# Performance work log

Hardware: AMD Instinct MI355X
Metric: run time of the kernel (lower is better)

Reference implementation:

```python
"""Hybrid chunk-causal streaming encoder trunk, DEPTH layers, final RMSNorm.

Input  x: (BATCH, SEQ, D_MODEL) float32.  Output: (BATCH, SEQ, D_MODEL).
Even layers: parallel head groups of multi-head latent attention (MLA, low-rank
q / kv compression + decoupled rotary key, block-causal chunk mask) and
stick-breaking attention (no softmax, no positions, strictly causal), sharing one
combined input projection and one output projection (outputs concatenated).
Odd layers: chunked band attention (own chunk + 8 previous chunks) with a learned
per-head bias indexed by clipped relative distance.
Every layer: pre-RMSNorm -> mixer -> residual add, pre-RMSNorm -> SwiGLU -> residual add.
"""
import functools
import jax, jax.numpy as jnp
from jax import lax

D_MODEL = 1024
BATCH = 8
SEQ = 2048
DEPTH = 2

CHUNK = 64
Q_BLOCK = 128
MLA_HEADS = 8
MLA_NOPE = 64
MLA_ROPE = 32
MLA_V = 64
Q_LORA = 384
KV_LORA = 256
ROPE_THETA = 10000.0
SB_HEADS = 8
SB_DIM = 64
C_HEADS = 16
C_DIM = 64
LEFT_CHUNKS = 8
BAND = (LEFT_CHUNKS + 1) * CHUNK
REL_CLIP = 256
D_FF = -(-8 * D_MODEL // (3 * 256)) * 256
EVEN_IN = Q_LORA + KV_LORA + MLA_ROPE + 3 * SB_HEADS * SB_DIM
MIX_EVEN = MLA_HEADS * MLA_V + SB_HEADS * SB_DIM
MIX_ODD = C_HEADS * C_DIM
N_EVEN = (DEPTH + 1) // 2
N_ODD = DEPTH // 2
RMS_EPS = 1e-6


def rms_norm(x, g):
    x32 = x.astype(jnp.float32)
    y = x32 * lax.rsqrt(jnp.mean(x32 * x32, axis=-1, keepdims=True) + RMS_EPS)
    return (y * g.astype(jnp.float32)).astype(x.dtype)


def rope_tables(seq, dim):
    pos = jnp.arange(seq, dtype=jnp.float32)
    inv_freq = ROPE_THETA ** (-jnp.arange(0, dim, 2, dtype=jnp.float32) / dim)
    ang = pos[:, None] * inv_freq[None, :]
    return jnp.cos(ang), jnp.sin(ang)


def apply_rope(x, cos, sin):
    half = x.shape[-1] // 2
    c, s = cos.astype(x.dtype), sin.astype(x.dtype)
    x1, x2 = x[..., :half], x[..., half:]
    return jnp.concatenate([x1 * c - x2 * s, x2 * c + x1 * s], axis=-1)


def swiglu(u, w_gate, w_up, w_down):
    return (jax.nn.silu(u @ w_gate) * (u @ w_up)) @ w_down


def mla_stick_breaking_mixer(u, w_in, g_cq, w_uq, g_ckv, w_ukv, w_out):
    """Parallel head groups: MLA (8 heads) | stick-breaking (8 heads). u: (B,S,D)."""
    bsz, seq, _ = u.shape
    proj = u @ w_in
    o1 = Q_LORA
    o2 = o1 + KV_LORA
    o3 = o2 + MLA_ROPE
    nb = SB_HEADS * SB_DIM
    c_q, c_kv, k_r = proj[..., :o1], proj[..., o1:o2], proj[..., o2:o3]
    q_b = proj[..., o3:o3 + nb].reshape(bsz, seq, SB_HEADS, SB_DIM)
    k_b = proj[..., o3 + nb:o3 + 2 * nb].reshape(bsz, seq, SB_HEADS, SB_DIM)
    v_b = proj[..., o3 + 2 * nb:].reshape(bsz, seq, SB_HEADS, SB_DIM)

    cos, sin = rope_tables(seq, MLA_ROPE)
    q_a = (rms_norm(c_q, g_cq) @ w_uq).reshape(bsz, seq, MLA_HEADS, MLA_NOPE + MLA_ROPE)
    q_a = jnp.concatenate([q_a[..., :MLA_NOPE],
                           apply_rope(q_a[..., MLA_NOPE:], cos[:, None, :], sin[:, None, :])], axis=-1)
    kv = (rms_norm(c_kv, g_ckv) @ w_ukv).reshape(bsz, seq, MLA_HEADS, MLA_NOPE + MLA_V)
    k_rope = apply_rope(k_r, cos, sin)
    k_a = jnp.concatenate([kv[..., :MLA_NOPE],
                           jnp.broadcast_to(k_rope[:, :, None, :], (bsz, seq, MLA_HEADS, MLA_ROPE))], axis=-1)
    v_a = kv[..., MLA_NOPE:]
    scale_a = (MLA_NOPE + MLA_ROPE) ** -0.5
    scale_b = SB_DIM ** -0.5

    outs_a, outs_b = [], []
    for blk in range(seq // Q_BLOCK):
        t0 = blk * Q_BLOCK
        kend = t0 + Q_BLOCK
        t_pos = t0 + jnp.arange(Q_BLOCK)[:, None]
        s_pos = jnp.arange(kend)[None, :]
        s_a = jnp.einsum('bqhd,bkhd->bhqk', q_a[:, t0:kend], k_a[:, :kend]).astype(jnp.float32) * scale_a
        chunk_ok = (s_pos // CHUNK) <= (t_pos // CHUNK)
        p_a = jax.nn.softmax(jnp.where(chunk_ok, s_a, -jnp.inf), axis=-1)
        outs_a.append(jnp.einsum('bhqk,bkhd->bqhd', p_a.astype(v_a.dtype), v_a[:, :kend]))
        z = jnp.einsum('bqhd,bkhd->bhqk', q_b[:, t0:kend], k_b[:, :kend]).astype(jnp.float32) * scale_b
        before = s_pos < t_pos
        log_keep = jnp.where(before, jax.nn.log_sigmoid(-z), 0.0)
        log_between = lax.cumsum(log_keep, axis=3, reverse=True) - log_keep
        w_b = jnp.where(before, jnp.exp(jax.nn.log_sigmoid(z) + log_between), 0.0)
        outs_b.append(jnp.einsum('bhqk,bkhd->bqhd', w_b.astype(v_b.dtype), v_b[:, :kend]))

    o_a = jnp.concatenate(outs_a, axis=1).reshape(bsz, seq, MLA_HEADS * MLA_V)
    o_b = jnp.concatenate(outs_b, axis=1).reshape(bsz, seq, SB_HEADS * SB_DIM)
    return jnp.concatenate([o_a, o_b], axis=-1) @ w_out


def chunk_band_mixer(u, w_qkv, rel_bias, w_out):
    """Each chunk attends to itself and the previous LEFT_CHUNKS chunks. u: (B,S,D)."""
    bsz, seq, _ = u.shape
    n_chunks = seq // CHUNK
    qkv = (u @ w_qkv).reshape(bsz, n_chunks, CHUNK, 3, C_HEADS, C_DIM)
    q, k, v = qkv[:, :, :, 0], qkv[:, :, :, 1], qkv[:, :, :, 2]
    pad = ((0, 0), (LEFT_CHUNKS, 0), (0, 0), (0, 0), (0, 0))
    k_p = jnp.pad(k, pad)
    v_p = jnp.pad(v, pad)
    scores = jnp.concatenate(
        [jnp.einsum('bnqhd,bnkhd->bnhqk', q, k_p[:, i:i + n_chunks]) for i in range(LEFT_CHUNKS + 1)],
        axis=-1).astype(jnp.float32) * (C_DIM ** -0.5)
    q_in = jnp.arange(CHUNK)[:, None]
    j = jnp.arange(BAND)[None, :]
    rel = (LEFT_CHUNKS - j // CHUNK) * CHUNK + q_in - j % CHUNK
    bias = rel_bias[:, jnp.clip(rel, -REL_CLIP, REL_CLIP) + REL_CLIP]
    valid = (jnp.arange(n_chunks)[:, None] - LEFT_CHUNKS + j // CHUNK) >= 0
    scores = scores + bias.astype(jnp.float32)[None, None]
    p = jax.nn.softmax(jnp.where(valid[None, :, None, None, :], scores, -jnp.inf), axis=-1).astype(v.dtype)
    parts = [jnp.einsum('bnhqk,bnkhd->bnqhd', p[..., i * CHUNK:(i + 1) * CHUNK], v_p[:, i:i + n_chunks])
             for i in range(LEFT_CHUNKS + 1)]
    o = functools.reduce(jnp.add, parts)
    return o.reshape(bsz, seq, MIX_ODD) @ w_out


def setup_inputs(seed: int = 0) -> dict:
    key = jax.random.key(seed)
    ks = jax.random.split(key, 17)
    f32 = jnp.float32

    def nrm(k, shape, fan_in):
        return jax.random.normal(k, shape, f32) * (fan_in ** -0.5)

    def gain(k, shape):
        return 1.0 + 0.05 * jax.random.normal(k, shape, f32)

    return {
        "x": jax.random.normal(ks[0], (BATCH, SEQ, D_MODEL), f32),
        "ev_w_in": nrm(ks[1], (N_EVEN, D_MODEL, EVEN_IN), D_MODEL),
        "ev_g_cq": gain(ks[2], (N_EVEN, Q_LORA)),
        "ev_w_uq": nrm(ks[3], (N_EVEN, Q_LORA, MLA_HEADS * (MLA_NOPE + MLA_ROPE)), Q_LORA),
        "ev_g_ckv": gain(ks[4], (N_EVEN, KV_LORA)),
        "ev_w_ukv": nrm(ks[5], (N_EVEN, KV_LORA, MLA_HEADS * (MLA_NOPE + MLA_V)), KV_LORA),
        "ev_w_out": nrm(ks[6], (N_EVEN, MIX_EVEN, D_MODEL), MIX_EVEN),
        "od_w_qkv": nrm(ks[7], (N_ODD, D_MODEL, 3 * MIX_ODD), D_MODEL),
        "od_rel_bias": 0.1 * jax.random.normal(ks[8], (N_ODD, C_HEADS, 2 * REL_CLIP + 1), f32),
        "od_w_out": nrm(ks[9], (N_ODD, MIX_ODD, D_MODEL), MIX_ODD),
        "g_mix": gain(ks[10], (DEPTH, D_MODEL)),
        "g_ffn": gain(ks[11], (DEPTH, D_MODEL)),
        "w_gate": nrm(ks[12], (DEPTH, D_MODEL, D_FF), D_MODEL),
        "w_up": nrm(ks[13], (DEPTH, D_MODEL, D_FF), D_MODEL),
        "w_down": nrm(ks[14], (DEPTH, D_FF, D_MODEL), D_FF),
        "g_final": gain(ks[15], (D_MODEL,)),
    }


def reference(x, ev_w_in, ev_g_cq, ev_w_uq, ev_g_ckv, ev_w_ukv, ev_w_out,
              od_w_qkv, od_rel_bias, od_w_out, g_mix, g_ffn, w_gate, w_up, w_down, g_final):
    h = x
    for layer in range(DEPTH):
        u = rms_norm(h, g_mix[layer])
        if layer % 2 == 0:
            i = layer // 2
            h = h + mla_stick_breaking_mixer(u, ev_w_in[i], ev_g_cq[i], ev_w_uq[i],
                                             ev_g_ckv[i], ev_w_ukv[i], ev_w_out[i])
        else:
            i = layer // 2
            h = h + chunk_band_mixer(u, od_w_qkv[i], od_rel_bias[i], od_w_out[i])
        u = rms_norm(h, g_ffn[layer])
        h = h + swiglu(u, w_gate[layer], w_up[layer], w_down[layer])
    return rms_norm(h, g_final)
```

## Files before the change

### kernel.hip

```cpp
#include <hip/hip_runtime.h>
#include <hip/hip_cooperative_groups.h>
#include <cstdio>
#include <cstdint>
namespace cg = cooperative_groups;
#define REP_MLA 1
#define REP_SB 1
#define REP_BAND 1
#define REP_GU 1

#define LAS __attribute__((address_space(3)))
typedef unsigned short bf16_t;
typedef short bf16x8 __attribute__((ext_vector_type(8)));
typedef float f32x4 __attribute__((ext_vector_type(4)));
typedef float f32x2 __attribute__((ext_vector_type(2)));
typedef unsigned u32x4 __attribute__((ext_vector_type(4)));
typedef unsigned u32x2 __attribute__((ext_vector_type(2)));

constexpr int MTOK = 16384, SEQ = 2048, DM = 1024, DFF = 2816;
constexpr int NPROJ = 2208, NPROJ_P = 2304;
constexpr int C_CKV = 384, C_KR = 640, C_QB = 672, C_KB = 1184, C_VB = 1696;
constexpr int NQA = 768, NKVA = 1024, NQKV = 3072;
constexpr float RMS_EPS = 1e-6f;
constexpr float LOG2E = 1.4426950408889634f;
constexpr float QSCALE_A = 0.10206207261596577f * LOG2E;
constexpr float QSCALE_C = 0.125f * LOG2E;

constexpr size_t KiB = 1024, MiB = 1u << 20;
constexpr size_t WS_SSQ = 216 * MiB;
constexpr size_t WS_ROPE = 512 * KiB;
constexpr size_t WS_CTL = 768 * KiB, CTL_BYTES = 32 * KiB; constexpr int CW_PANEL = 4096;
constexpr size_t WS_WIN = 1 * MiB;
constexpr size_t WS_WUQ = WS_WIN + (size_t)NPROJ_P * DM * 2;
constexpr size_t WS_WUKV = WS_WUQ + (size_t)NQA * 384 * 2;
constexpr size_t WS_WO0 = WS_WUKV + (size_t)NKVA * 256 * 2;
constexpr size_t WS_WGU0 = WS_WO0 + (size_t)DM * DM * 2;
constexpr size_t WS_WD0 = WS_WGU0 + (size_t)2 * DFF * DM * 2;
constexpr size_t WS_WQKV = WS_WD0 + (size_t)DM * DFF * 2;
constexpr size_t WS_WO1 = WS_WQKV + (size_t)NQKV * DM * 2;
constexpr size_t WS_WGU1 = WS_WO1 + (size_t)DM * DM * 2;
constexpr size_t WS_WD1 = WS_WGU1 + (size_t)2 * DFF * DM * 2;
constexpr size_t WS_WEND = WS_WD1 + (size_t)DM * DFF * 2;
constexpr size_t WS_HB = 50 * MiB;
constexpr size_t WS_A = 82 * MiB;
constexpr size_t WS_ATT = 178 * MiB;
constexpr size_t WS_SSQP = 210 * MiB;
constexpr size_t WS_END = 218 * MiB;
static_assert(WS_WEND <= WS_HB, "weights fit");
constexpr size_t OUT_QA = 0, OUT_KVA = 24 * MiB;

constexpr int NTHREADS = 512;
constexpr int LDS_BYTES = 147456;

typedef __bf16 bf16x2_t __attribute__((ext_vector_type(2)));
__device__ __forceinline__ unsigned cvt_pk_bf16(float lo, float hi) { const f32x2 v = {lo, hi}; const bf16x2_t b = __builtin_convertvector(v, bf16x2_t); return __builtin_bit_cast(unsigned, b); }
__device__ __forceinline__ float bflo(unsigned w) { return __uint_as_float(w << 16); }
__device__ __forceinline__ float bfhi(unsigned w) { return __uint_as_float(w & 0xffff0000u); }
__device__ __forceinline__ void unpack8(const u32x4 w, float* f) {
    f[0] = bflo(w.x); f[1] = bfhi(w.x); f[2] = bflo(w.y); f[3] = bfhi(w.y); f[4] = bflo(w.z); f[5] = bfhi(w.z); f[6] = bflo(w.w); f[7] = bfhi(w.w);
}
__device__ __forceinline__ float wave_sum(float v) {
#pragma unroll
    for (int o = 1; o < 64; o <<= 1) v += __shfl_xor(v, o);
    return v;
}
__device__ __forceinline__ float dot4(const f32x4 a) { return (a[0] * a[0] + a[1] * a[1]) + (a[2] * a[2] + a[3] * a[3]); }

struct Unit { int pm, pn; };
typedef unsigned long long u64;
__device__ __forceinline__ u64 ssq_fix(float s) { const unsigned hi = (unsigned)s; const unsigned lo = (unsigned)((s - (float)hi) * 4294967296.0f); return ((u64)hi << 32) | (u64)lo; }
__device__ __forceinline__ float ssq_val(const u64 v) { return (float)(unsigned)(v >> 32) + (float)(unsigned)v * 2.3283064365386963e-10f; }
__device__ __forceinline__ float ssq_get(const u64* p, int row) { return ssq_val(p[row]); }
__device__ __forceinline__ void ssq_add(u64* p, int row, float s) { atomicAdd(p + row, ssq_fix(s)); }


template <int MODE> struct EpiScale {
    static constexpr bool PERM = false, AFTER_DRAIN = false;
    bf16_t* O; int ldc; const u64* ssq_in; float inv_n; u64* ssq_a; u64* ssq_b; const f32x2* rope;
    __device__ __forceinline__ void operator()(const f32x4 (&acc)[2][2][4][2], const Unit& u, int wr, int wc, int fr, int fq) const {
        const int cb0 = u.pn * 256 + wc * 32;
        u64 sv[2][4];
#pragma unroll
        for (int ai = 0; ai < 2; ++ai)
#pragma unroll
            for (int m = 0; m < 4; ++m) sv[ai][m] = ssq_in[u.pm * 256 + ai * 128 + wr * 64 + m * 16 + fr];
#pragma unroll
        for (int ai = 0; ai < 2; ++ai)
#pragma unroll
            for (int m = 0; m < 4; ++m) {
                const int row = u.pm * 256 + ai * 128 + wr * 64 + m * 16 + fr;
                const float r = rsqrtf(ssq_val(sv[ai][m]) * inv_n + RMS_EPS);
                const int pos = row & (SEQ - 1);
#pragma unroll
                for (int bj = 0; bj < 2; ++bj) {
                    const int cb = cb0 + 128 * bj;
                    float sc = r;
                    if (MODE == 1) sc *= QSCALE_A;
                    if (MODE == 3) { if (cb < 1024) sc *= QSCALE_C; }
                    f32x4 v0 = acc[ai][bj][m][0] * sc, v1 = acc[ai][bj][m][1] * sc;
                    bool ropeg = false;
                    if (MODE == 0) ropeg = (cb == C_KR);
                    if (MODE == 1) ropeg = ((cb % 96) == 64);
                    if (ropeg) {
#pragma unroll
                        for (int j = 0; j < 4; ++j) { const f32x2 cs = rope[pos * 16 + 4 * fq + j]; const float x1 = v0[j], x2 = v1[j]; v0[j] = x1 * cs.x - x2 * cs.y; v1[j] = x2 * cs.x + x1 * cs.y; }
                    }
                    if (MODE == 0) {
                        if (cb < C_KR) { float s = dot4(v0) + dot4(v1); s += __shfl_xor(s, 16); s += __shfl_xor(s, 32); if (fq == 0) ssq_add(cb < C_CKV ? ssq_a : ssq_b, row, s); }
                    }
                    bf16_t* p = O + (size_t)row * ldc + cb + 4 * fq;
                    u32x2 w0, w1; w0.x = cvt_pk_bf16(v0[0], v0[1]); w0.y = cvt_pk_bf16(v0[2], v0[3]); w1.x = cvt_pk_bf16(v1[0], v1[1]); w1.y = cvt_pk_bf16(v1[2], v1[3]);
                    *(u32x2*)p = w0; *(u32x2*)(p + 16) = w1;
                }
            }
    }
};

struct EpiResid {
    static constexpr bool PERM = false, AFTER_DRAIN = false;
    bf16_t* hb; u64* ssq;
    __device__ __forceinline__ void operator()(const f32x4 (&acc)[2][2][4][2], const Unit& u, int wr, int wc, int fr, int fq) const {
#pragma unroll
        for (int ai = 0; ai < 2; ++ai) {
            u32x2 b[4][2][2];
#pragma unroll
            for (int m = 0; m < 4; ++m)
#pragma unroll
                for (int bj = 0; bj < 2; ++bj)
#pragma unroll
                    for (int n = 0; n < 2; ++n) b[m][bj][n] = *(const u32x2*)(hb + (size_t)(u.pm * 256 + ai * 128 + wr * 64 + m * 16 + fr) * DM + u.pn * 256 + bj * 128 + wc * 32 + 16 * n + 4 * fq);
#pragma unroll
            for (int m = 0; m < 4; ++m) {
                const int row = u.pm * 256 + ai * 128 + wr * 64 + m * 16 + fr;
                float s = 0.f;
#pragma unroll
                for (int bj = 0; bj < 2; ++bj)
#pragma unroll
                    for (int n = 0; n < 2; ++n) {
                        const size_t off = (size_t)row * DM + u.pn * 256 + bj * 128 + wc * 32 + 16 * n + 4 * fq;
                        const f32x4 a = acc[ai][bj][m][n]; const u32x2 bb = b[m][bj][n];
                        f32x4 h; h[0] = bflo(bb.x) + a[0]; h[1] = bfhi(bb.x) + a[1]; h[2] = bflo(bb.y) + a[2]; h[3] = bfhi(bb.y) + a[3];
                        u32x2 w; w.x = cvt_pk_bf16(h[0], h[1]); w.y = cvt_pk_bf16(h[2], h[3]); *(u32x2*)(hb + off) = w;
                        s += dot4(h);
                    }
                s += __shfl_xor(s, 16); s += __shfl_xor(s, 32);
                if (fq == 0) ssq_add(ssq, row, s);
            }
            asm volatile("" ::: "memory");
        }
    }
};

struct EpiSwiglu {
    static constexpr bool PERM = true, AFTER_DRAIN = false;
    bf16_t* O; const u64* ssq_in;
    __device__ __forceinline__ void operator()(const f32x4 (&acc)[2][2][4][2], const Unit& u, int wr, int wc, int fr, int fq) const {
        u64 sv[2][4];
#pragma unroll
        for (int ai = 0; ai < 2; ++ai)
#pragma unroll
            for (int m = 0; m < 4; ++m) sv[ai][m] = ssq_in[u.pm * 256 + ai * 128 + wr * 64 + m * 16 + fr];
#pragma unroll
        for (int ai = 0; ai < 2; ++ai)
#pragma unroll
            for (int m = 0; m < 4; ++m) {
                const int row = u.pm * 256 + ai * 128 + wr * 64 + m * 16 + fr;
                const float r = rsqrtf(ssq_val(sv[ai][m]) * (1.0f / DM) + RMS_EPS);
                float a[8];
#pragma unroll
                for (int n = 0; n < 2; ++n)
#pragma unroll
                    for (int j = 0; j < 4; ++j) { const float g = acc[ai][0][m][n][j] * r, uu = acc[ai][1][m][n][j] * r; a[4 * n + j] = g * __builtin_amdgcn_rcpf(1.0f + __expf(-g)) * uu; }
                u32x4 w; w.x = cvt_pk_bf16(a[0], a[1]); w.y = cvt_pk_bf16(a[2], a[3]); w.z = cvt_pk_bf16(a[4], a[5]); w.w = cvt_pk_bf16(a[6], a[7]);
                *(u32x4*)(O + (size_t)row * DFF + u.pn * 128 + wc * 32 + 8 * fq) = w;
            }
    }
};

struct EpiFinal {
    static constexpr bool PERM = false, AFTER_DRAIN = true;
    const bf16_t* hb; u64* ssq; unsigned* cnt; const float* gfin; float* out;
    __device__ __forceinline__ void operator()(const f32x4 (&)[2][2][4][2], const Unit&, int, int, int, int) const {}
    __device__ __forceinline__ void fused(f32x4 (&acc)[2][2][4][2], const Unit& u, int wr, int wc, int fr, int fq, LAS unsigned char*, int, int) const {
#pragma unroll
        for (int ai = 0; ai < 2; ++ai) {
            u32x2 b[4][2][2];
#pragma unroll
            for (int m = 0; m < 4; ++m)
#pragma unroll
                for (int bj = 0; bj < 2; ++bj)
#pragma unroll
                    for (int n = 0; n < 2; ++n) b[m][bj][n] = *(const u32x2*)(hb + (size_t)(u.pm * 256 + ai * 128 + wr * 64 + m * 16 + fr) * DM + u.pn * 256 + bj * 128 + wc * 32 + 16 * n + 4 * fq);
#pragma unroll
            for (int m = 0; m < 4; ++m) {
                const int row = u.pm * 256 + ai * 128 + wr * 64 + m * 16 + fr;
                float s = 0.f;
#pragma unroll
                for (int bj = 0; bj < 2; ++bj)
#pragma unroll
                    for (int n = 0; n < 2; ++n) {
                        const f32x4 a = acc[ai][bj][m][n]; const u32x2 bb = b[m][bj][n];
                        f32x4 h; h[0] = bflo(bb.x) + a[0]; h[1] = bfhi(bb.x) + a[1]; h[2] = bflo(bb.y) + a[2]; h[3] = bfhi(bb.y) + a[3];
                        acc[ai][bj][m][n] = h; s += dot4(h);
                    }
                s += __shfl_xor(s, 16); s += __shfl_xor(s, 32);
                if (fq == 0) { const u64 prev = atomicAdd(ssq + row, ssq_fix(s)); asm volatile("" :: "v"(prev)); }
            }
            asm volatile("" ::: "memory");
        }
        asm volatile("s_waitcnt vmcnt(0)" ::: "memory");
        __syncthreads();
        if (threadIdx.x == 0) {
            unsigned* c = cnt + 16 * u.pm;
            __hip_atomic_fetch_add(c, 1u, __ATOMIC_RELEASE, __HIP_MEMORY_SCOPE_AGENT);
            unsigned sp = 0;
            while (__hip_atomic_load(c, __ATOMIC_RELAXED, __HIP_MEMORY_SCOPE_AGENT) < 4u) { __builtin_amdgcn_s_sleep(1); if (++sp > (1u << 22)) break; }
            __builtin_amdgcn_fence(__ATOMIC_ACQUIRE, "agent");
            asm volatile("s_waitcnt vmcnt(0)" ::: "memory");
        }
        __syncthreads();
        u64 sv[2][4];
#pragma unroll
        for (int ai = 0; ai < 2; ++ai)
#pragma unroll
            for (int m = 0; m < 4; ++m) sv[ai][m] = __hip_atomic_load(ssq + (u.pm * 256 + ai * 128 + wr * 64 + m * 16 + fr), __ATOMIC_RELAXED, __HIP_MEMORY_SCOPE_AGENT);
        f32x4 g4[2][2];
#pragma unroll
        for (int bj = 0; bj < 2; ++bj)
#pragma unroll
            for (int n = 0; n < 2; ++n) g4[bj][n] = *(const f32x4*)(gfin + u.pn * 256 + bj * 128 + wc * 32 + 16 * n + 4 * fq);
#pragma unroll
        for (int ai = 0; ai < 2; ++ai)
#pragma unroll
            for (int m = 0; m < 4; ++m) {
                const int row = u.pm * 256 + ai * 128 + wr * 64 + m * 16 + fr;
                const float r = rsqrtf(ssq_val(sv[ai][m]) * (1.0f / DM) + RMS_EPS);
#pragma unroll
                for (int bj = 0; bj < 2; ++bj)
#pragma unroll
                    for (int n = 0; n < 2; ++n) *(f32x4*)(out + (size_t)row * DM + u.pn * 256 + bj * 128 + wc * 32 + 16 * n + 4 * fq) = acc[ai][bj][m][n] * r * g4[bj][n];
            }
    }
};

__host__ __device__ __forceinline__ int perm32(int rho) { const int n = rho >> 4, i = rho & 15; return 8 * (i >> 2) + 4 * n + (i & 3); }
template <class Epi>
__device__ __forceinline__ void gemm_naive(const bf16_t* A, int lda, const bf16_t* Bt, int ldb, int nM, int nN, int K, const Epi& E) {
    constexpr bool PERM = Epi::PERM;
    const int tid = threadIdx.x, wid = tid >> 6, lane = tid & 63, wr = wid >> 2, wc = wid & 3, fr = lane & 15, fq = lane >> 4;
    for (int unit = blockIdx.x; unit < nM * nN; unit += gridDim.x) {
        Unit u; u.pm = unit / nN; u.pn = unit % nN;
        f32x4 acc[2][2][4][2];
#pragma unroll
        for (int a = 0; a < 2; ++a)
#pragma unroll
            for (int b = 0; b < 2; ++b)
#pragma unroll
                for (int m = 0; m < 4; ++m)
#pragma unroll
                    for (int n = 0; n < 2; ++n) acc[a][b][m][n] = (f32x4){0.f, 0.f, 0.f, 0.f};
        const bf16_t* Ab = A + (size_t)(u.pm * 256 + wr * 64 + fr) * lda + 8 * fq;
        const bf16_t* Bb = Bt + (size_t)(u.pn * 256 + wc * 32) * ldb + 8 * fq;
        const int br0 = PERM ? perm32(fr) : fr, br1 = PERM ? perm32(16 + fr) : 16 + fr;
        for (int k0 = 0; k0 < K; k0 += 32) {
            bf16x8 af[2][4], bq[2][2];
#pragma unroll
            for (int ai = 0; ai < 2; ++ai)
#pragma unroll
                for (int m = 0; m < 4; ++m) af[ai][m] = *(const bf16x8*)(Ab + (size_t)(ai * 128 + m * 16) * lda + k0);
#pragma unroll
            for (int bj = 0; bj < 2; ++bj) { bq[bj][0] = *(const bf16x8*)(Bb + (size_t)(bj * 128 + br0) * ldb + k0); bq[bj][1] = *(const bf16x8*)(Bb + (size_t)(bj * 128 + br1) * ldb + k0); }
#pragma unroll
            for (int ai = 0; ai < 2; ++ai)
#pragma unroll
                for (int bj = 0; bj < 2; ++bj)
#pragma unroll
                    for (int m = 0; m < 4; ++m)
#pragma unroll
                        for (int n = 0; n < 2; ++n) acc[ai][bj][m][n] = __builtin_amdgcn_mfma_f32_16x16x32_bf16(bq[bj][n], af[ai][m], acc[ai][bj][m][n], 0, 0, 0);
        }
        E(acc, u, wr, wc, fr, fq);
    }
}

#define PG8_LAS __attribute__((address_space(3)))
constexpr int BM = 256, BK = 64, HALF = 128, HTB = HALF * BK * 2  , STAGE_BYTES = 8 * HTB, NXCD = 8, WGM = 8;
__host__ __device__ __forceinline__ int lds_byte(int r, int c) { const int st = (r >> 4) * 2 + (c >> 5), rr = r & 15, cc = c & 31, ob = rr * 64 + cc * 2; return st * 1024 + (ob ^ (((ob >> 9) & 1) << 5)); }
__host__ __device__ __forceinline__ void stage_rc(int b, int& R, int& C) { const int st = b / 1024, sb = b % 1024, swz = sb ^ (((sb >> 9) & 1) << 5); R = (st >> 1) * 16 + swz / 64; C = (st & 1) * 32 + (swz % 64) / 2; }
struct Gemm { const bf16_t* A; const bf16_t* Bt; int M, N, K, lda, ldb; };
struct StaticOrder {
    int nM, nN, nwg, G, c;
    __host__ __device__ void init(int M, int N, int G_, int c_) { nM = M / BM; nN = N / BM; nwg = nM * nN; G = G_; c = c_; }
    __host__ __device__ bool next(int i, Unit& u) const {
// ... 271 lines not shown
                lrow += rs;
            } else {
                const bool need_mask = (64 * kt + 63 >= t0w);
                const int kvb = 64 * kt + 4 * hi;
                float gs[8], lkq0[16], lkq1[16];
#pragma unroll
                for (int g = 0; g < 8; ++g) {
                    float s4 = 0.f;
#pragma unroll
                    for (int c = 0; c < 4; ++c) {
                        const int r = 4 * (g & 3) + c;
                        const float z2 = ((g < 4) ? p0[r] : p1[r]) * (0.125f * LOG2E);
                        const float sp2 = fmaxf(z2, 0.f) + __builtin_amdgcn_logf(1.0f + __builtin_amdgcn_exp2f(-fabsf(z2)));
                        const bool valid = !need_mask || (kvb + 8 * g + c < trow);
                        const float lk = valid ? -sp2 : 0.f;
                        const float ls = valid ? (z2 - sp2) : -1e30f;
                        if (g < 4) { p0[r] = ls; } else { p1[r] = ls; }
                        s4 += lk;
                        if (g < 4) { lkq0[r] = lk; } else { lkq1[r] = lk; }
                    }
                    gs[g] = s4;
                }
                float run = 0.f, after[8];
#pragma unroll
                for (int g = 7; g >= 0; --g) { const float pg = __shfl_xor(gs[g], 32); after[g] = run + (hi == 0 ? pg : 0.f); run += gs[g] + pg; }
#pragma unroll
                for (int g = 0; g < 8; ++g) {
                    float suf = carry + after[g];
#pragma unroll
                    for (int c = 3; c >= 0; --c) {
                        const int r = 4 * (g & 3) + c;
                        if (g < 4) { p0[r] = __builtin_amdgcn_exp2f(p0[r] + suf); suf += lkq0[r]; } else { p1[r] = __builtin_amdgcn_exp2f(p1[r] + suf); suf += lkq1[r]; }
                    }
                }
                carry += run;
            }
            if (MODE == 1) {
#pragma unroll
                for (int jj = 0; jj < 4; ++jj) { va[jj] = *(const LAS bf16x8*)(Vt + l31 * AT_VSTR + 8 * hi + 16 * jj); vb[jj] = *(const LAS bf16x8*)(Vt + (32 + l31) * AT_VSTR + 8 * hi + 16 * jj); }
            }
            const bf16x8 pb0 = pack8(p0[0], p0[1], p0[2], p0[3], p0[4], p0[5], p0[6], p0[7]), pb1 = pack8(p0[8], p0[9], p0[10], p0[11], p0[12], p0[13], p0[14], p0[15]);
            const bf16x8 pb2 = pack8(p1[0], p1[1], p1[2], p1[3], p1[4], p1[5], p1[6], p1[7]), pb3 = pack8(p1[8], p1[9], p1[10], p1[11], p1[12], p1[13], p1[14], p1[15]);
            o0 = __builtin_amdgcn_mfma_f32_32x32x16_bf16(va[0], pb0, o0, 0, 0, 0); o1 = __builtin_amdgcn_mfma_f32_32x32x16_bf16(vb[0], pb0, o1, 0, 0, 0);
            o0 = __builtin_amdgcn_mfma_f32_32x32x16_bf16(va[1], pb1, o0, 0, 0, 0); o1 = __builtin_amdgcn_mfma_f32_32x32x16_bf16(vb[1], pb1, o1, 0, 0, 0);
            o0 = __builtin_amdgcn_mfma_f32_32x32x16_bf16(va[2], pb2, o0, 0, 0, 0); o1 = __builtin_amdgcn_mfma_f32_32x32x16_bf16(vb[2], pb2, o1, 0, 0, 0);
            o0 = __builtin_amdgcn_mfma_f32_32x32x16_bf16(va[3], pb3, o0, 0, 0, 0); o1 = __builtin_amdgcn_mfma_f32_32x32x16_bf16(vb[3], pb3, o1, 0, 0, 0);
            };
    bool brk = false;
#define AT_ITER(i, SL, SS) do { \
        const int kt_ = AT_KT(i); \
        AT_LOAD(AT_KT(((i) + 2 < nt) ? (i) + 2 : nt - 1), SL);        \
        if (AT_PART(kt_)) compute((i) & 1, kt_); \
        if ((i) + 1 < nt) AT_STORE(((i) + 1) & 1, SS); \
        if (MODE == 1) { const int done_ = __all(carry < -151.0f) ? 1 : 0; if (lane == 0) flags[((i) & 1) * 8 + wid] = done_; } \
        AT_BAR(); \
        if (MODE == 1) { int alld_ = 1; \
            _Pragma("unroll") for (int w8 = 0; w8 < 8; ++w8) alld_ &= flags[((i) & 1) * 8 + w8]; \
            if (alld_) brk = true; } } while (0)
    AT_LOAD(AT_KT(0), A);
    AT_LOAD(AT_KT(nt > 1 ? 1 : 0), B);
    if (MODE == 2) { ((LAS float*)(lds + AT_OFF_BIAS))[tid] = bz0 * LOG2E; if (tid == 0) ((LAS float*)(lds + AT_OFF_BIAS))[512] = bz1 * LOG2E;
        if (TWOH) { ((LAS float*)(lds + AT_OFF_H1 + AT_OFF_BIAS))[tid] = bz2 * LOG2E; if (tid == 0) ((LAS float*)(lds + AT_OFF_H1 + AT_OFF_BIAS))[512] = bz3 * LOG2E; } }
    AT_STORE(0, A);
    AT_BAR();
    for (int i = 0; i < nt; i += 2) {
        AT_ITER(i, A, B);
        if (brk || i + 1 >= nt) break;
        AT_ITER(i + 1, B, A);
        if (brk) break;
    }
    if (MODE == 1) { if (brk) AT_BAR(); }
#undef AT_ITER
#undef AT_PART
#undef AT_VT8
#undef AT_BAR
    float inv = 1.0f;
    if (MODE != 1) { const float lt = lrow + __shfl_xor(lrow, 32); inv = 1.0f / lt; }
    bf16_t* orow = Op + (size_t)trow * DM + 4 * hi;
#pragma unroll
    for (int g = 0; g < 4; ++g) {
        u32x2 w0, w1;
        w0.x = cvt_pk_bf16(o0[4 * g] * inv, o0[4 * g + 1] * inv); w0.y = cvt_pk_bf16(o0[4 * g + 2] * inv, o0[4 * g + 3] * inv);
        w1.x = cvt_pk_bf16(o1[4 * g] * inv, o1[4 * g + 1] * inv); w1.y = cvt_pk_bf16(o1[4 * g + 2] * inv, o1[4 * g + 3] * inv);
        *(u32x2*)(orow + 8 * g) = w0; *(u32x2*)(orow + 32 + 8 * g) = w1;
    }
#undef AT_KT
#undef AT_LOAD
#undef AT_STORE
}


#define XB_TMO      128
#define XB_XCNT(j)  (256  + 64 * (j))
#define XB_XSUB(j)  (1280 + 64 * (j))
#define XB_XGEN(j)  (2304 + 64 * (j))
#define XB_TOP      3328
#define XB_TOPGEN   3392
#define XCD_BAR_WORDS 3456
#define XB_SPIN_CAP (1u << 18)
__device__ __forceinline__ unsigned xb_ld(unsigned* p)              { return __hip_atomic_load(p, __ATOMIC_RELAXED, __HIP_MEMORY_SCOPE_AGENT); }
__device__ __forceinline__ unsigned xb_add(unsigned* p, unsigned v) { return __hip_atomic_fetch_add(p, v, __ATOMIC_RELAXED, __HIP_MEMORY_SCOPE_AGENT); }
__device__ __forceinline__ unsigned xb_xcc_id() { return (unsigned)__builtin_amdgcn_s_getreg((3 << 11) | 20) & 0xFu; }
#define XB_SPIN(cond, bar) do { unsigned _sp = 0; while (cond) { __builtin_amdgcn_s_sleep(1); \
    if ((++_sp & 255u) == 0u) { if (xb_ld(&(bar)[XB_TMO])) break; if (_sp > XB_SPIN_CAP) { atomicAdd(&(bar)[XB_TMO], 1u); break; } } } } while (0)
struct XcdBarrier { unsigned* bar; unsigned x; volatile LAS unsigned* st; };
__device__ __forceinline__ XcdBarrier xcd_barrier_post(unsigned* bar, volatile LAS unsigned* st) {
    XcdBarrier b; b.bar = bar; b.x = xb_xcc_id(); b.st = st;
    if (threadIdx.x == 0) (void)xb_add(&bar[XB_XCNT(b.x)], 1u);
    return b;
}
__device__ __forceinline__ void xcd_barrier_complete(unsigned* bar, unsigned x, unsigned& nloc, unsigned& nx) {
    const unsigned G = gridDim.x * gridDim.y * gridDim.z;
    unsigned sum, cnt, mine, sp = 0u;
    for (;;) {
        sum = 0u; cnt = 0u; mine = 0u;
#pragma unroll
        for (unsigned j = 0; j < 16; ++j) { const unsigned c = xb_ld(&bar[XB_XCNT(j)]); sum += c; cnt += (c > 0u) ? 1u : 0u; mine = (j == x) ? c : mine; }
        if (sum == G) break;
        __builtin_amdgcn_s_sleep(1);
        if ((++sp & 255u) == 0u) { if (xb_ld(&bar[XB_TMO])) break; if (sp > XB_SPIN_CAP) { atomicAdd(&bar[XB_TMO], 1u); break; } }
    }
    nloc = mine > 0u ? mine : 1u; nx = cnt > 0u ? cnt : 1u;
}
__device__ __forceinline__ void xcd_barrier(const XcdBarrier& b) {
    asm volatile("s_waitcnt vmcnt(0)" ::: "memory");
    __syncthreads();
    if (threadIdx.x == 0) {
        unsigned* bar = b.bar;
        __builtin_amdgcn_s_waitcnt(0);
        unsigned nloc = b.st[0], nx = b.st[1];
        if (nloc == 0u) { xcd_barrier_complete(bar, b.x, nloc, nx); b.st[0] = nloc; b.st[1] = nx; }
        const unsigned old = xb_add(&bar[XB_XSUB(b.x)], 1u);
        const unsigned gen = old / nloc;
        if (old + 1u == (gen + 1u) * nloc) {
            __builtin_amdgcn_fence(__ATOMIC_RELEASE, "agent");
            asm volatile("s_waitcnt vmcnt(0)" ::: "memory");
            const unsigned og = xb_add(&bar[XB_TOP], 1u);
// ... 154 lines not shown
    __syncthreads();
    const XcdBarrier xbar = xcd_barrier_post((unsigned*)(args.ws + WS_CTL), (volatile LAS unsigned*)((LAS unsigned char*)lds + LDS_BYTES - 64));
#define GRID_SYNC() xcd_barrier(xbar)
#endif
#ifdef USE_NAIVE_GEMM
#define GEMM(A, lda, Bt, ldb, M, N, K, E) gemm_naive(A, lda, Bt, ldb, (M) / 256, (N) / 256, K, E)
#else
#define GEMM(A, lda, Bt, ldb, M, N, K, E) gemm_fast((LAS unsigned char*)lds, A, lda, Bt, ldb, M, N, K, E)
#endif
    const int G = gridDim.x;
    const int vcu = (G % 8 == 0) ? (int)(blockIdx.x % 8) * (G / 8) + (int)(blockIdx.x / 8) : (int)blockIdx.x;
    LAS unsigned char* ldsp = (LAS unsigned char*)lds;
    unsigned char* ws = args.ws;
    const float* x = args.in[0];
    float* out = args.out;
    u64* ssq = (u64*)(ws + WS_SSQ);
    f32x2* rope = (f32x2*)(ws + WS_ROPE);
    bf16_t* Win = (bf16_t*)(ws + WS_WIN); bf16_t* Wuq = (bf16_t*)(ws + WS_WUQ); bf16_t* Wukv = (bf16_t*)(ws + WS_WUKV); bf16_t* Wo0 = (bf16_t*)(ws + WS_WO0);
    bf16_t* Wgu0 = (bf16_t*)(ws + WS_WGU0); bf16_t* Wd0 = (bf16_t*)(ws + WS_WD0); bf16_t* Wqkv = (bf16_t*)(ws + WS_WQKV); bf16_t* Wo1 = (bf16_t*)(ws + WS_WO1);
    bf16_t* Wgu1 = (bf16_t*)(ws + WS_WGU1); bf16_t* Wd1 = (bf16_t*)(ws + WS_WD1);
    bf16_t* HB = (bf16_t*)(ws + WS_HB); bf16_t* PROJ = (bf16_t*)(ws + WS_A); bf16_t* QKV = (bf16_t*)(ws + WS_A); bf16_t* ACT = (bf16_t*)(ws + WS_A); bf16_t* ATT = (bf16_t*)(ws + WS_ATT);
    bf16_t* QA = (bf16_t*)((unsigned char*)out + OUT_QA); bf16_t* KVA = (bf16_t*)((unsigned char*)out + OUT_KVA);

    {
        const int tid = threadIdx.x, lane = tid & 63, wave = __builtin_amdgcn_readfirstlane(tid >> 6);
        LAS float* scr = (LAS float*)((LAS unsigned char*)lds + wave * 16384);
        const int gw = blockIdx.x * 8 + wave, NGW = G * 8;
        const bool offload = (G == 256);
        for (int it = gw; it < (offload ? CV_R0 : CV_NITEMS); it += NGW) CONV_ITEM(it);
        for (int i = blockIdx.x * NTHREADS + tid; i < (NPROJ_P - NPROJ) * DM / 8; i += G * NTHREADS) ((u32x4*)(Win + (size_t)NPROJ * DM))[i] = (u32x4){0u, 0u, 0u, 0u};
        for (int i = blockIdx.x * NTHREADS + tid; i < 6 * MTOK; i += G * NTHREADS) ssq[MTOK + i] = 0ull;
        for (int i = blockIdx.x * NTHREADS + tid; i < SEQ * 16; i += G * NTHREADS) {
            const int pos = i >> 4, fi = i & 15;
            const float inv_freq = __builtin_amdgcn_exp2f(-(float)fi * (13.287712379549449f / 16.0f));
            const float ang = (float)pos * inv_freq;
            float tr = ang * 0.15915494309189535f; tr -= floorf(tr);
            rope[i] = (f32x2){__builtin_amdgcn_cosf(tr), __builtin_amdgcn_sinf(tr)};
        }
        for (int m = gw; m < MTOK; m += NGW) {
            const f32x4* xr = (const f32x4*)(x + (size_t)m * DM) + lane; f32x4 v[4]; float s = 0.f;
#pragma unroll
            for (int j = 0; j < 4; ++j) { v[j] = xr[64 * j]; s += dot4(v[j]); }
            s = wave_sum(s);
            if (lane == 0) ssq[m] = ssq_fix(s);
#pragma unroll
            for (int j = 0; j < 4; ++j) { u32x2 w; w.x = cvt_pk_bf16(v[j][0], v[j][1]); w.y = cvt_pk_bf16(v[j][2], v[j][3]); *((u32x2*)(HB + (size_t)m * DM) + lane + 64 * j) = w; }
        }
    }
    GRID_SYNC();
    { EpiScale<0> E{PROJ, NPROJ_P, ssq, 1.0f / DM, ssq + MTOK, ssq + 2 * MTOK, rope}; GEMM(HB, DM, Win, DM, MTOK, NPROJ_P, DM, E); }
    CONV_TAIL(64, CV_R0, CV_R1);
    GRID_SYNC();
    { EpiScale<1> E{QA, NQA, ssq + MTOK, 1.0f / 384, nullptr, nullptr, rope}; GEMM(PROJ, NPROJ_P, Wuq, 384, MTOK, NQA, 384, E); }
    { EpiScale<2> E{KVA, NKVA, ssq + 2 * MTOK, 1.0f / 256, nullptr, nullptr, rope}; GEMM(PROJ + C_CKV, NPROJ_P, Wukv, 256, MTOK, NKVA, 256, E); }
    GRID_SYNC();
#ifdef NAIVE_ATTN
    attn_mla_naive(QA, KVA, PROJ, ATT);
    attn_sb_naive(PROJ, ATT);
#else
    for (int u = vcu; u < 256; u += G) {
        const int bh = u >> 2, j = u & 3, b = bh >> 3, h = bh & 7;
        const size_t rb = (size_t)b * SEQ;
        for (int k = 0; k < 2 * REP_MLA; ++k) { const int qt = (k & 1) ? 7 - j : j;
            attn_unit<0>(ldsp, 256 * qt, QA + rb * NQA + h * 96, NQA, KVA + rb * NKVA + h * 128, NKVA, PROJ + rb * NPROJ_P + C_KR, NPROJ_P, KVA + rb * NKVA + h * 128 + 64, NKVA, ATT + rb * DM + h * 64, nullptr); }
    }
    for (int u = vcu; u < 256; u += G) {
        const int bhp = u >> 3, j = u & 7, b = bhp >> 2, hp = bhp & 3;
        const size_t rb = (size_t)b * SEQ;
        for (int k = 0; k < 2 * REP_SB; ++k) { const int qt = (k & 1) ? 15 - j : j;
            attn_unit<1, true>(ldsp, 128 * qt, PROJ + rb * NPROJ_P + C_QB + hp * 128, NPROJ_P, PROJ + rb * NPROJ_P + C_KB + hp * 128, NPROJ_P, nullptr, 0, PROJ + rb * NPROJ_P + C_VB + hp * 128, NPROJ_P, ATT + rb * DM + 512 + hp * 128, nullptr); }
    }
#endif
    GRID_SYNC();
    { EpiResid E{HB, ssq + 3 * MTOK}; GEMM(ATT, DM, Wo0, DM, MTOK, DM, DM, E); }
    GRID_SYNC();
    for (int rep = 0; rep < REP_GU; ++rep) { EpiSwiglu E{ACT, ssq + 3 * MTOK}; GEMM(HB, DM, Wgu0, DM, MTOK, 2 * DFF, DM, E); }
    CONV_TAIL(128, CV_R1, CV_NITEMS);
    GRID_SYNC();
    { EpiResid E{HB, ssq + 4 * MTOK}; GEMM(ACT, DFF, Wd0, DFF, MTOK, DM, DFF, E); }
    GRID_SYNC();
    { EpiScale<3> E{QKV, NQKV, ssq + 4 * MTOK, 1.0f / DM, nullptr, nullptr, rope}; GEMM(HB, DM, Wqkv, DM, MTOK, NQKV, DM, E); }
    GRID_SYNC();
#ifdef NAIVE_ATTN
    attn_band_naive(QKV, args.in[8], ATT);
#else
    for (int u = vcu; u < 256; u += G) {
        const int bhp = u >> 2, j = u & 3, b = bhp >> 3, hp = bhp & 7;
        const size_t rb = (size_t)b * SEQ;
        for (int k = 0; k < 4 * REP_BAND; ++k) { const int kk = k & 3; const int qt = (kk == 0) ? j : (kk == 1) ? 7 - j : (kk == 2) ? 8 + j : 15 - j;
            attn_unit<2, true>(ldsp, 128 * qt, QKV + rb * NQKV + hp * 128, NQKV, QKV + rb * NQKV + 1024 + hp * 128, NQKV, nullptr, 0, QKV + rb * NQKV + 2048 + hp * 128, NQKV, ATT + rb * DM + hp * 128, args.in[8] + (2 * hp) * 513); }
    }
#endif
    GRID_SYNC();
    { EpiResid E{HB, ssq + 5 * MTOK}; GEMM(ATT, DM, Wo1, DM, MTOK, DM, DM, E); }
    GRID_SYNC();
    { EpiSwiglu E{ACT, ssq + 5 * MTOK}; GEMM(HB, DM, Wgu1, DM, MTOK, 2 * DFF, DM, E); }
    GRID_SYNC();
    if (G == 256) {
        EpiFinal E{HB, ssq + 6 * MTOK, (unsigned*)(args.ws + WS_CTL) + CW_PANEL, args.in[15], out};
        gemm_fast((LAS unsigned char*)lds, ACT, DFF, Wd1, DFF, MTOK, DM, DFF, E);
        return;
    }
    { EpiResid E{HB, ssq + 6 * MTOK}; GEMM(ACT, DFF, Wd1, DFF, MTOK, DM, DFF, E); }
    GRID_SYNC();
    {
        const int tid = threadIdx.x, lane = tid & 63, wave = __builtin_amdgcn_readfirstlane(tid >> 6); (void)tid;
        const int gw = blockIdx.x * 8 + wave, NGW = G * 8;
        const f32x4* gf = (const f32x4*)args.in[15] + lane;
        for (int m = gw; m < MTOK; m += NGW) {
            const float r = rsqrtf(ssq_get(ssq + 6 * MTOK, m) * (1.0f / DM) + RMS_EPS);
            f32x4* p = (f32x4*)(out + (size_t)m * DM) + lane; const u32x2* hp = (const u32x2*)(HB + (size_t)m * DM) + lane;
#pragma unroll
            for (int j = 0; j < 4; ++j) { const u32x2 hv = hp[64 * j]; const f32x4 g4 = gf[64 * j]; f32x4 o; o[0] = bflo(hv.x) * r * g4[0]; o[1] = bfhi(hv.x) * r * g4[1]; o[2] = bflo(hv.y) * r * g4[2]; o[3] = bfhi(hv.y) * r * g4[3]; p[64 * j] = o; }
        }
    }
}

extern "C" void kernel_launch(void* const* d_in, const int* in_sizes, int n_in, void* d_out, int out_size, void* d_ws, size_t ws_size, hipStream_t stream) {
    static int grid = 0;
    if (grid == 0) {
        int dev = 0, cus = 0, per_cu = 0;
        hipGetDevice(&dev);
        hipDeviceGetAttribute(&cus, hipDeviceAttributeMultiprocessorCount, dev);
        hipFuncSetAttribute((const void*)fwd_megakernel, hipFuncAttributeMaxDynamicSharedMemorySize, LDS_BYTES);
        hipOccupancyMaxActiveBlocksPerMultiprocessor(&per_cu, (const void*)fwd_megakernel, NTHREADS, LDS_BYTES);
        if (per_cu < 1) per_cu = 1;
        if (per_cu > 1) per_cu = 1;
        grid = cus * per_cu;
        if (n_in != 16 || out_size != MTOK * DM || ws_size < WS_END) { fprintf(stderr, "kernel_launch: unexpected shapes n_in %d out %d ws %zu\n", n_in, out_size, ws_size); }
    }
    Args a{};
    for (int i = 0; i < 16; ++i) a.in[i] = (const float*)d_in[i];
    a.out = (float*)d_out; a.ws = (unsigned char*)d_ws;
    hipMemsetAsync((char*)d_ws + WS_CTL, 0, CTL_BYTES, stream);
// ... 5 lines not shown
```

Before: 1.069 ms.

## Permute GEMM epilogue columns for 16-byte stores and widen attention output writes

Switches every GEMM epilogue to the permuted-column mode (PERM=true), so each lane writes 8 contiguous bf16 values with one 16-byte store instead of two 8-byte stores. Residual loads, the final-norm path and RoPE are adjusted to match: RoPE now pairs values across lanes with a shuffle. The attention output is packed through lane shuffles into 16-byte stores. It also loosens the stick-breaking early-exit threshold from -151 to -128, which can skip more work but may change numerics slightly.

After: 1.020 ms. -4.6%, faster.

```diff
diff --git a/kernel.hip b/kernel.hip
--- a/kernel.hip
+++ b/kernel.hip
@@ -74,7 +74,7 @@
 
 
 template <int MODE> struct EpiScale {
-    static constexpr bool PERM = false, AFTER_DRAIN = false;
+    static constexpr bool PERM = true, AFTER_DRAIN = false;
     bf16_t* O; int ldc; const u64* ssq_in; float inv_n; u64* ssq_a; u64* ssq_b; const f32x2* rope;
     __device__ __forceinline__ void operator()(const f32x4 (&acc)[2][2][4][2], const Unit& u, int wr, int wc, int fr, int fq) const {
         const int cb0 = u.pn * 256 + wc * 32;
@@ -95,53 +95,82 @@
                     const int cb = cb0 + 128 * bj;
                     float sc = r;
                     if (MODE == 1) sc *= QSCALE_A;
-                    if (MODE == 3) { if (cb < 1024) sc *= QSCALE_C; }
                     f32x4 v0 = acc[ai][bj][m][0] * sc, v1 = acc[ai][bj][m][1] * sc;
                     bool ropeg = false;
                     if (MODE == 0) ropeg = (cb == C_KR);
                     if (MODE == 1) ropeg = ((cb % 96) == 64);
                     if (ropeg) {
-#pragma unroll
-                        for (int j = 0; j < 4; ++j) { const f32x2 cs = rope[pos * 16 + 4 * fq + j]; const float x1 = v0[j], x2 = v1[j]; v0[j] = x1 * cs.x - x2 * cs.y; v1[j] = x2 * cs.x + x1 * cs.y; }
+                        const float sgn = (fq < 2) ? -1.0f : 1.0f;
+                        const f32x2* rp = rope + pos * 16 + 8 * (fq & 1);
+#pragma unroll
+                        for (int j = 0; j < 4; ++j) {
+                            const float o0 = __shfl_xor(v0[j], 32), o1 = __shfl_xor(v1[j], 32); const f32x2 c0 = rp[j], c1 = rp[4 + j];
+                            v0[j] = v0[j] * c0.x + sgn * o0 * c0.y; v1[j] = v1[j] * c1.x + sgn * o1 * c1.y;
+                        }
                     }
                     if (MODE == 0) {
                         if (cb < C_KR) { float s = dot4(v0) + dot4(v1); s += __shfl_xor(s, 16); s += __shfl_xor(s, 32); if (fq == 0) ssq_add(cb < C_CKV ? ssq_a : ssq_b, row, s); }
                     }
-                    bf16_t* p = O + (size_t)row * ldc + cb + 4 * fq;
-                    u32x2 w0, w1; w0.x = cvt_pk_bf16(v0[0], v0[1]); w0.y = cvt_pk_bf16(v0[2], v0[3]); w1.x = cvt_pk_bf16(v1[0], v1[1]); w1.y = cvt_pk_bf16(v1[2], v1[3]);
-                    *(u32x2*)p = w0; *(u32x2*)(p + 16) = w1;
+                    u32x4 w; w.x = cvt_pk_bf16(v0[0], v0[1]); w.y = cvt_pk_bf16(v0[2], v0[3]); w.z = cvt_pk_bf16(v1[0], v1[1]); w.w = cvt_pk_bf16(v1[2], v1[3]);
+                    *(u32x4*)(O + (size_t)row * ldc + cb + 8 * fq) = w;
                 }
             }
     }
 };
 
+template <int MODE> struct EpiScaleP {
+    static constexpr bool PERM = true, AFTER_DRAIN = false;
+    bf16_t* O; int ldc; const u64* ssq_in; float inv_n;
+    __device__ __forceinline__ void operator()(const f32x4 (&acc)[2][2][4][2], const Unit& u, int wr, int wc, int fr, int fq) const {
+        const int cb0 = u.pn * 256 + wc * 32;
+        u64 sv[2][4];
+#pragma unroll
+        for (int ai = 0; ai < 2; ++ai)
+#pragma unroll
+            for (int m = 0; m < 4; ++m) sv[ai][m] = ssq_in[u.pm * 256 + ai * 128 + wr * 64 + m * 16 + fr];
+#pragma unroll
+        for (int ai = 0; ai < 2; ++ai)
+#pragma unroll
+            for (int m = 0; m < 4; ++m) {
+                const int row = u.pm * 256 + ai * 128 + wr * 64 + m * 16 + fr;
+                const float r = rsqrtf(ssq_val(sv[ai][m]) * inv_n + RMS_EPS);
+#pragma unroll
+                for (int bj = 0; bj < 2; ++bj) {
+                    const int cb = cb0 + 128 * bj;
+                    float sc = r;
+                    if (MODE == 3) { if (cb < 1024) sc *= QSCALE_C; }
+                    const f32x4 v0 = acc[ai][bj][m][0] * sc, v1 = acc[ai][bj][m][1] * sc;
+                    u32x4 w; w.x = cvt_pk_bf16(v0[0], v0[1]); w.y = cvt_pk_bf16(v0[2], v0[3]); w.z = cvt_pk_bf16(v1[0], v1[1]); w.w = cvt_pk_bf16(v1[2], v1[3]);
+                    *(u32x4*)(O + (size_t)row * ldc + cb + 8 * fq) = w;
+                }
+            }
+    }
+};
+
 struct EpiResid {
-    static constexpr bool PERM = false, AFTER_DRAIN = false;
+    static constexpr bool PERM = true, AFTER_DRAIN = false;
     bf16_t* hb; u64* ssq;
     __device__ __forceinline__ void operator()(const f32x4 (&acc)[2][2][4][2], const Unit& u, int wr, int wc, int fr, int fq) const {
 #pragma unroll
         for (int ai = 0; ai < 2; ++ai) {
-            u32x2 b[4][2][2];
+            u32x4 b[4][2];
 #pragma unroll
             for (int m = 0; m < 4; ++m)
 #pragma unroll
-                for (int bj = 0; bj < 2; ++bj)
-#pragma unroll
-                    for (int n = 0; n < 2; ++n) b[m][bj][n] = *(const u32x2*)(hb + (size_t)(u.pm * 256 + ai * 128 + wr * 64 + m * 16 + fr) * DM + u.pn * 256 + bj * 128 + wc * 32 + 16 * n + 4 * fq);
+                for (int bj = 0; bj < 2; ++bj) b[m][bj] = *(const u32x4*)(hb + (size_t)(u.pm * 256 + ai * 128 + wr * 64 + m * 16 + fr) * DM + u.pn * 256 + bj * 128 + wc * 32 + 8 * fq);
 #pragma unroll
             for (int m = 0; m < 4; ++m) {
                 const int row = u.pm * 256 + ai * 128 + wr * 64 + m * 16 + fr;
                 float s = 0.f;
 #pragma unroll
-                for (int bj = 0; bj < 2; ++bj)
-#pragma unroll
-                    for (int n = 0; n < 2; ++n) {
-                        const size_t off = (size_t)row * DM + u.pn * 256 + bj * 128 + wc * 32 + 16 * n + 4 * fq;
-                        const f32x4 a = acc[ai][bj][m][n]; const u32x2 bb = b[m][bj][n];
-                        f32x4 h; h[0] = bflo(bb.x) + a[0]; h[1] = bfhi(bb.x) + a[1]; h[2] = bflo(bb.y) + a[2]; h[3] = bfhi(bb.y) + a[3];
-                        u32x2 w; w.x = cvt_pk_bf16(h[0], h[1]); w.y = cvt_pk_bf16(h[2], h[3]); *(u32x2*)(hb + off) = w;
-                        s += dot4(h);
-                    }
+                for (int bj = 0; bj < 2; ++bj) {
+                    const f32x4 a0 = acc[ai][bj][m][0], a1 = acc[ai][bj][m][1]; const u32x4 bb = b[m][bj];
+                    f32x4 h0, h1; h0[0] = bflo(bb.x) + a0[0]; h0[1] = bfhi(bb.x) + a0[1]; h0[2] = bflo(bb.y) + a0[2]; h0[3] = bfhi(bb.y) + a0[3];
+                    h1[0] = bflo(bb.z) + a1[0]; h1[1] = bfhi(bb.z) + a1[1]; h1[2] = bflo(bb.w) + a1[2]; h1[3] = bfhi(bb.w) + a1[3];
+                    u32x4 w; w.x = cvt_pk_bf16(h0[0], h0[1]); w.y = cvt_pk_bf16(h0[2], h0[3]); w.z = cvt_pk_bf16(h1[0], h1[1]); w.w = cvt_pk_bf16(h1[2], h1[3]);
+                    *(u32x4*)(hb + (size_t)row * DM + u.pn * 256 + bj * 128 + wc * 32 + 8 * fq) = w;
+                    s += dot4(h0) + dot4(h1);
+                }
                 s += __shfl_xor(s, 16); s += __shfl_xor(s, 32);
                 if (fq == 0) ssq_add(ssq, row, s);
             }
@@ -177,31 +206,28 @@
 };
 
 struct EpiFinal {
-    static constexpr bool PERM = false, AFTER_DRAIN = true;
+    static constexpr bool PERM = true, AFTER_DRAIN = true;
     const bf16_t* hb; u64* ssq; unsigned* cnt; const float* gfin; float* out;
     __device__ __forceinline__ void operator()(const f32x4 (&)[2][2][4][2], const Unit&, int, int, int, int) const {}
     __device__ __forceinline__ void fused(f32x4 (&acc)[2][2][4][2], const Unit& u, int wr, int wc, int fr, int fq, LAS unsigned char*, int, int) const {
 #pragma unroll
         for (int ai = 0; ai < 2; ++ai) {
-            u32x2 b[4][2][2];
+            u32x4 b[4][2];
 #pragma unroll
             for (int m = 0; m < 4; ++m)
 #pragma unroll
-                for (int bj = 0; bj < 2; ++bj)
-#pragma unroll
-                    for (int n = 0; n < 2; ++n) b[m][bj][n] = *(const u32x2*)(hb + (size_t)(u.pm * 256 + ai * 128 + wr * 64 + m * 16 + fr) * DM + u.pn * 256 + bj * 128 + wc * 32 + 16 * n + 4 * fq);
+                for (int bj = 0; bj < 2; ++bj) b[m][bj] = *(const u32x4*)(hb + (size_t)(u.pm * 256 + ai * 128 + wr * 64 + m * 16 + fr) * DM + u.pn * 256 + bj * 128 + wc * 32 + 8 * fq);
 #pragma unroll
             for (int m = 0; m < 4; ++m) {
                 const int row = u.pm * 256 + ai * 128 + wr * 64 + m * 16 + fr;
                 float s = 0.f;
 #pragma unroll
-                for (int bj = 0; bj < 2; ++bj)
-#pragma unroll
-                    for (int n = 0; n < 2; ++n) {
-                        const f32x4 a = acc[ai][bj][m][n]; const u32x2 bb = b[m][bj][n];
-                        f32x4 h; h[0] = bflo(bb.x) + a[0]; h[1] = bfhi(bb.x) + a[1]; h[2] = bflo(bb.y) + a[2]; h[3] = bfhi(bb.y) + a[3];
-                        acc[ai][bj][m][n] = h; s += dot4(h);
-                    }
+                for (int bj = 0; bj < 2; ++bj) {
+                    const f32x4 a0 = acc[ai][bj][m][0], a1 = acc[ai][bj][m][1]; const u32x4 bb = b[m][bj];
+                    f32x4 h0, h1; h0[0] = bflo(bb.x) + a0[0]; h0[1] = bfhi(bb.x) + a0[1]; h0[2] = bflo(bb.y) + a0[2]; h0[3] = bfhi(bb.y) + a0[3];
+                    h1[0] = bflo(bb.z) + a1[0]; h1[1] = bfhi(bb.z) + a1[1]; h1[2] = bflo(bb.w) + a1[2]; h1[3] = bfhi(bb.w) + a1[3];
+                    acc[ai][bj][m][0] = h0; acc[ai][bj][m][1] = h1; s += dot4(h0) + dot4(h1);
+                }
                 s += __shfl_xor(s, 16); s += __shfl_xor(s, 32);
                 if (fq == 0) { const u64 prev = atomicAdd(ssq + row, ssq_fix(s)); asm volatile("" :: "v"(prev)); }
             }
@@ -227,7 +253,7 @@
 #pragma unroll
         for (int bj = 0; bj < 2; ++bj)
 #pragma unroll
-            for (int n = 0; n < 2; ++n) g4[bj][n] = *(const f32x4*)(gfin + u.pn * 256 + bj * 128 + wc * 32 + 16 * n + 4 * fq);
+            for (int n = 0; n < 2; ++n) g4[bj][n] = *(const f32x4*)(gfin + u.pn * 256 + bj * 128 + wc * 32 + 8 * fq + 4 * n);
 #pragma unroll
         for (int ai = 0; ai < 2; ++ai)
 #pragma unroll
@@ -237,7 +263,7 @@
 #pragma unroll
                 for (int bj = 0; bj < 2; ++bj)
 #pragma unroll
-                    for (int n = 0; n < 2; ++n) *(f32x4*)(out + (size_t)row * DM + u.pn * 256 + bj * 128 + wc * 32 + 16 * n + 4 * fq) = acc[ai][bj][m][n] * r * g4[bj][n];
+                    for (int n = 0; n < 2; ++n) *(f32x4*)(out + (size_t)row * DM + u.pn * 256 + bj * 128 + wc * 32 + 8 * fq + 4 * n) = acc[ai][bj][m][n] * r * g4[bj][n];
             }
     }
 };
@@ -615,7 +641,7 @@
         AT_LOAD(AT_KT(((i) + 2 < nt) ? (i) + 2 : nt - 1), SL);        \
         if (AT_PART(kt_)) compute((i) & 1, kt_); \
         if ((i) + 1 < nt) AT_STORE(((i) + 1) & 1, SS); \
-        if (MODE == 1) { const int done_ = __all(carry < -151.0f) ? 1 : 0; if (lane == 0) flags[((i) & 1) * 8 + wid] = done_; } \
+        if (MODE == 1) { const int done_ = __all(carry < -128.0f) ? 1 : 0; if (lane == 0) flags[((i) & 1) * 8 + wid] = done_; } \
         AT_BAR(); \
         if (MODE == 1) { int alld_ = 1; \
             _Pragma("unroll") for (int w8 = 0; w8 < 8; ++w8) alld_ &= flags[((i) & 1) * 8 + w8]; \
@@ -639,13 +665,22 @@
 #undef AT_BAR
     float inv = 1.0f;
     if (MODE != 1) { const float lt = lrow + __shfl_xor(lrow, 32); inv = 1.0f / lt; }
-    bf16_t* orow = Op + (size_t)trow * DM + 4 * hi;
-#pragma unroll
-    for (int g = 0; g < 4; ++g) {
-        u32x2 w0, w1;
-        w0.x = cvt_pk_bf16(o0[4 * g] * inv, o0[4 * g + 1] * inv); w0.y = cvt_pk_bf16(o0[4 * g + 2] * inv, o0[4 * g + 3] * inv);
-        w1.x = cvt_pk_bf16(o1[4 * g] * inv, o1[4 * g + 1] * inv); w1.y = cvt_pk_bf16(o1[4 * g + 2] * inv, o1[4 * g + 3] * inv);
-        *(u32x2*)(orow + 8 * g) = w0; *(u32x2*)(orow + 32 + 8 * g) = w1;
+    bf16_t* orow = Op + (size_t)trow * DM;
+#pragma unroll
+    for (int gp = 0; gp < 2; ++gp) {
+        const int g0 = 2 * gp, g1 = 2 * gp + 1;
+        u32x2 wa0, wa1, wb0, wb1;
+        wa0.x = cvt_pk_bf16(o0[4 * g0] * inv, o0[4 * g0 + 1] * inv); wa0.y = cvt_pk_bf16(o0[4 * g0 + 2] * inv, o0[4 * g0 + 3] * inv);
+        wa1.x = cvt_pk_bf16(o0[4 * g1] * inv, o0[4 * g1 + 1] * inv); wa1.y = cvt_pk_bf16(o0[4 * g1 + 2] * inv, o0[4 * g1 + 3] * inv);
+        wb0.x = cvt_pk_bf16(o1[4 * g0] * inv, o1[4 * g0 + 1] * inv); wb0.y = cvt_pk_bf16(o1[4 * g0 + 2] * inv, o1[4 * g0 + 3] * inv);
+        wb1.x = cvt_pk_bf16(o1[4 * g1] * inv, o1[4 * g1 + 1] * inv); wb1.y = cvt_pk_bf16(o1[4 * g1 + 2] * inv, o1[4 * g1 + 3] * inv);
+        const u32x2 sa = hi ? wa0 : wa1, sb = hi ? wb0 : wb1;
+        u32x2 ra, rb; ra.x = __shfl_xor(sa.x, 32); ra.y = __shfl_xor(sa.y, 32); rb.x = __shfl_xor(sb.x, 32); rb.y = __shfl_xor(sb.y, 32);
+        u32x4 qa, qb;
+        if (hi) { qa = (u32x4){ra.x, ra.y, wa1.x, wa1.y}; qb = (u32x4){rb.x, rb.y, wb1.x, wb1.y}; }
+        else    { qa = (u32x4){wa0.x, wa0.y, ra.x, ra.y}; qb = (u32x4){wb0.x, wb0.y, rb.x, rb.y}; }
+        const int col = 8 * (hi ? g1 : g0);
+        *(u32x4*)(orow + col) = qa; *(u32x4*)(orow + 32 + col) = qb;
     }
 #undef AT_KT
 #undef AT_LOAD
@@ -906,7 +941,7 @@
     CONV_TAIL(64, CV_R0, CV_R1);
     GRID_SYNC();
     { EpiScale<1> E{QA, NQA, ssq + MTOK, 1.0f / 384, nullptr, nullptr, rope}; GEMM(PROJ, NPROJ_P, Wuq, 384, MTOK, NQA, 384, E); }
-    { EpiScale<2> E{KVA, NKVA, ssq + 2 * MTOK, 1.0f / 256, nullptr, nullptr, rope}; GEMM(PROJ + C_CKV, NPROJ_P, Wukv, 256, MTOK, NKVA, 256, E); }
+    { EpiScaleP<2> E{KVA, NKVA, ssq + 2 * MTOK, 1.0f / 256}; GEMM(PROJ + C_CKV, NPROJ_P, Wukv, 256, MTOK, NKVA, 256, E); }
     GRID_SYNC();
 #ifdef NAIVE_ATTN
     attn_mla_naive(QA, KVA, PROJ, ATT);
@@ -933,7 +968,7 @@
     GRID_SYNC();
     { EpiResid E{HB, ssq + 4 * MTOK}; GEMM(ACT, DFF, Wd0, DFF, MTOK, DM, DFF, E); }
     GRID_SYNC();
-    { EpiScale<3> E{QKV, NQKV, ssq + 4 * MTOK, 1.0f / DM, nullptr, nullptr, rope}; GEMM(HB, DM, Wqkv, DM, MTOK, NQKV, DM, E); }
+    { EpiScaleP<3> E{QKV, NQKV, ssq + 4 * MTOK, 1.0f / DM}; GEMM(HB, DM, Wqkv, DM, MTOK, NQKV, DM, E); }
     GRID_SYNC();
 #ifdef NAIVE_ATTN
     attn_band_naive(QKV, args.in[8], ATT);
```
